# Kernel tuning notes

Hardware: AMD Instinct MI355X
Metric: run time of the kernel (lower is better)

Reference implementation:

```python
import jax, jax.numpy as jnp
from jax import lax
import numpy as np

D_MODEL = 1024
BATCH = 32
SEQ = 256
DEPTH = 2
DEC_BATCH = 4
DEC_SEQ = 1024

GRID_W = 64
CHUNK = 16
N_EVEN = (DEPTH + 1) // 2
N_ODD = DEPTH // 2
EPS = 1e-6
H_A = 4
DK_A = 128
DV_A = 128
H_B = 4
DK_B = 64
DV_B = 128
GLA_RANK = 16
GLA_GATE_NORM = 16.0
H_C = 8
DK_C = 128
DV_C = 128
ROPE_BASE = 10000.0

W_A = H_A * DV_A
W_B = H_B * DV_B
W_EVEN = W_A + W_B
W_ODD = H_C * DV_C
EVEN_SPLITS = [H_A * DK_A, W_A, H_A * DK_A, H_A * DK_A, W_A, H_B * DK_B, H_B * DK_B, W_B, W_B, GLA_RANK, GLA_RANK]
EVEN_SPLIT_IDX = np.cumsum(EVEN_SPLITS)[:-1].tolist()
D_IN_EVEN = int(sum(EVEN_SPLITS))
ODD_SPLIT_IDX = [H_C * DK_C, 2 * H_C * DK_C, 2 * H_C * DK_C + W_ODD]
D_IN_ODD = 2 * H_C * DK_C + 2 * W_ODD


def rms_norm(x, w):
    xf = x.astype(jnp.float32)
    y = xf * lax.rsqrt(jnp.mean(xf * xf, axis=-1, keepdims=True) + EPS)
    return (y * w.astype(jnp.float32)).astype(x.dtype)


def group_rms_norm(o, w):
    b, t, h, v = o.shape
    of = o.astype(jnp.float32)
    y = of * lax.rsqrt(jnp.mean(of * of, axis=-1, keepdims=True) + EPS)
    return y.reshape(b, t, h * v) * w.astype(jnp.float32)


def grid_angles(T):
    rows = T // GRID_W
    t_row = jnp.repeat(jnp.arange(rows), GRID_W).astype(jnp.float32)
    t_col = jnp.tile(jnp.arange(GRID_W), rows).astype(jnp.float32)
    half = DK_C // 2
    inv = ROPE_BASE ** (-jnp.arange(0, half, 2, dtype=jnp.float32) / half)
    ang_r = t_row[:, None] * inv
    ang_c = t_col[:, None] * inv
    ang = jnp.concatenate([ang_r, ang_r, ang_c, ang_c], axis=-1)
    return jnp.cos(ang), jnp.sin(ang)


def apply_grid_rope(x, cos, sin):
    half = DK_C // 2
    qd = half // 2
    def rot(a):
        return jnp.concatenate([-a[..., qd:], a[..., :qd]], axis=-1)
    xr = jnp.concatenate([rot(x[..., :half]), rot(x[..., half:])], axis=-1)
    return x * cos[None, :, None, :] + xr * sin[None, :, None, :]


def chunk_gated_linear(q, k, v, log_g, s0):
    f32 = jnp.float32
    q, k, v, log_g, s0 = (a.astype(f32) for a in (q, k, v, log_g, s0))
    b_, t, h, kd = q.shape
    n = t // CHUNK
    rs = lambda a: a.reshape(b_, n, CHUNK, h, a.shape[-1])
    qc, kc, vc, gc = rs(q), rs(k), rs(v), rs(log_g)
    bcum = jnp.cumsum(gc, axis=2)
    b_last = bcum[:, :, -1]
    causal = jnp.tril(jnp.ones((CHUNK, CHUNK), dtype=bool))
    diff = bcum[:, :, :, None] - bcum[:, :, None, :]
    decay = jnp.exp(jnp.where(causal[None, None, :, :, None, None], diff, -jnp.inf))
    if log_g.shape[-1] == 1:
        scores = jnp.einsum('bnthk,bnshk->bntsh', qc, kc) * decay[..., 0]
    else:
        scores = jnp.einsum('bnthk,bnshk,bntshk->bntsh', qc, kc, decay)
    o_intra = jnp.einsum('bntsh,bnshv->bnthv', scores, vc)
    q_dec = qc * jnp.exp(bcum)
    k_dec = kc * jnp.exp(b_last[:, :, None] - bcum)
    chunk_kv = jnp.einsum('bnshk,bnshv->bnhkv', k_dec, vc)
    g_chunk = jnp.exp(b_last)

    def step(S, inp):
        g_n, kv_n = inp
        return g_n[..., None] * S + kv_n, S

    s_final, s_prev = lax.scan(step, s0, (jnp.moveaxis(g_chunk, 1, 0), jnp.moveaxis(chunk_kv, 1, 0)))
    s_prev = jnp.moveaxis(s_prev, 0, 1)
    o_inter = jnp.einsum('bnthk,bnhkv->bnthv', q_dec, s_prev)
    o = (o_intra + o_inter).reshape(b_, t, h, v.shape[-1])
    return o, s_final


def bidir_scan(q, k_pair, v, lg_pair, s0):
    flip = lambda a: a[:, ::-1]
    o_f, s_f = chunk_gated_linear(q, k_pair[0], v, lg_pair[0], s0[:, 0])
    o_b, s_b = chunk_gated_linear(flip(q), flip(k_pair[1]), flip(v), flip(lg_pair[1]), s0[:, 1])
    return o_f + flip(o_b), jnp.stack([s_f, s_b], axis=1)


def even_mixer(h, s0_a, s0_b, lb, w_in, gk_w, gk_b, gn_w, w_out):
    b_, t, _ = h.shape
    p = h @ w_in
    aq, ai, af_f, af_b, ag, bq, bk, bv, bg, bl_f, bl_b = jnp.split(p, EVEN_SPLIT_IDX, axis=-1)
    hd = lambda a, nh: a.reshape(b_, t, nh, -1)
    lbf = lb.astype(jnp.float32)
    def log_forget(a):
        return jnp.logaddexp(jnp.log(lbf), jnp.log1p(-lbf) + jax.nn.log_sigmoid(a.astype(jnp.float32)))
    lf_f = hd(log_forget(af_f), H_A)
    lf_b = hd(log_forget(af_b), H_A)
    o_a, st_a = bidir_scan(hd(jax.nn.silu(aq), H_A), (-jnp.expm1(lf_f), -jnp.expm1(lf_b)),
                           hd(ai, H_A), (lf_f, lf_b), s0_a)
    def gla_log_gate(low, d):
        return jax.nn.log_sigmoid((low @ gk_w[d] + gk_b[d]).astype(jnp.float32)) / GLA_GATE_NORM
    kb = hd(bk, H_B)
    o_b, st_b = bidir_scan(hd(bq, H_B) * (DK_B ** -0.5), (kb, kb), hd(bv, H_B),
                           (hd(gla_log_gate(bl_f, 0), H_B), hd(gla_log_gate(bl_b, 1), H_B)), s0_b)
    o = jnp.concatenate([o_a, o_b], axis=2)
    o = group_rms_norm(o, gn_w).astype(h.dtype) * jax.nn.silu(jnp.concatenate([ag, bg], axis=-1))
    return o @ w_out, st_a, st_b


def odd_mixer(h, s0, decay_logit, w_in, gn_w, w_out, rope):
    b_, t, _ = h.shape
    p = h @ w_in
    q, k, v, g = jnp.split(p, ODD_SPLIT_IDX, axis=-1)
    q = q.reshape(b_, t, H_C, DK_C)
    k = k.reshape(b_, t, H_C, DK_C) * (DK_C ** -0.5)
    if rope is not None:
        q = apply_grid_rope(q, rope[0], rope[1])
        k = apply_grid_rope(k, rope[0], rope[1])
    lg = jax.nn.log_sigmoid(decay_logit.astype(jnp.float32))
    lg_f = jnp.broadcast_to(lg[0][:, None], (b_, t, H_C, 1))
    lg_b = jnp.broadcast_to(lg[1][:, None], (b_, t, H_C, 1))
    o, st = bidir_scan(q, (k, k), v.reshape(b_, t, H_C, DV_C), (lg_f, lg_b), s0)
    o = group_rms_norm(o, gn_w).astype(h.dtype) * jax.nn.silu(g)
    return o @ w_out, st


def setup_inputs(seed: int = 0) -> dict:
    key = jax.random.key(seed)
    ks = jax.random.split(key, 24)
    f32 = jnp.float32
    nrm = lambda k, shape, s: jax.random.normal(k, shape, f32) * s
    ret_init = jnp.asarray(np.log(2.0 ** (5.0 + np.arange(H_C)) - 1.0), dtype=f32)
    return {
        "x_prompt": nrm(ks[0], (BATCH, SEQ, D_MODEL), 1.0),
        "x_sample": nrm(ks[1], (DEC_BATCH, DEC_SEQ, D_MODEL), 1.0),
        "state_hgrn": nrm(ks[2], (DEC_BATCH, N_EVEN, 2, H_A, DK_A, DV_A), 0.5),
        "state_gla": nrm(ks[3], (DEC_BATCH, N_EVEN, 2, H_B, DK_B, DV_B), 0.5),
        "state_ret": nrm(ks[4], (DEC_BATCH, N_ODD, 2, H_C, DK_C, DV_C), 1.0),
        "c": nrm(ks[5], (DEC_BATCH, D_MODEL), 1.0),
        "c_ctx": nrm(ks[6], (D_MODEL,), 1.0),
        "norm_w": 1.0 + nrm(ks[7], (DEPTH, D_MODEL), 0.02),
        "ada_w": nrm(ks[8], (DEPTH, D_MODEL, 3 * D_MODEL), 0.5 * D_MODEL ** -0.5),
        "ada_b": nrm(ks[9], (DEPTH, 3 * D_MODEL), 0.02),
        "w_in_even": nrm(ks[10], (N_EVEN, D_MODEL, D_IN_EVEN), D_MODEL ** -0.5),
        "hgrn_lb": nrm(ks[11], (N_EVEN + 1, H_A * DK_A), 0.5),
        "gla_gk_w": nrm(ks[12], (N_EVEN, 2, GLA_RANK, H_B * DK_B), GLA_RANK ** -0.5),
        "gla_gk_b": nrm(ks[13], (N_EVEN, 2, H_B * DK_B), 0.02),
        "gn_even": 1.0 + nrm(ks[14], (N_EVEN, W_EVEN), 0.02),
        "w_out_even": nrm(ks[15], (N_EVEN, W_EVEN, D_MODEL), W_EVEN ** -0.5),
        "w_in_odd": nrm(ks[16], (N_ODD, D_MODEL, D_IN_ODD), D_MODEL ** -0.5),
        "ret_decay": ret_init[None, None, :] + nrm(ks[17], (N_ODD, 2, H_C), 0.1),
        "gn_odd": 1.0 + nrm(ks[18], (N_ODD, W_ODD), 0.02),
        "w_out_odd": nrm(ks[19], (N_ODD, W_ODD, D_MODEL), W_ODD ** -0.5),
        "final_norm_w": 1.0 + nrm(ks[20], (D_MODEL,), 0.02),
    }


def reference(x_prompt, x_sample, state_hgrn, state_gla, state_ret, c, c_ctx, norm_w, ada_w, ada_b,
              w_in_even, hgrn_lb, gla_gk_w, gla_gk_b, gn_even, w_out_even, w_in_odd, ret_decay, gn_odd,
              w_out_odd, final_norm_w):
    f32 = jnp.float32
    b_ctx = x_prompt.shape[0]
    lbs = jnp.cumsum(jax.nn.softmax(hgrn_lb.astype(f32), axis=0), axis=0)
    cond_ctx = jax.nn.silu(c_ctx)[None, None, :]
    cond_lat = jax.nn.silu(c)[:, None, :]
    rope = grid_angles(x_sample.shape[1])
    x_c, x_l = x_prompt, x_sample
    new_hgrn, new_gla, new_ret = [], [], []
    for l in range(DEPTH):
        i = l // 2
        sh_c, sc_c, g_c = jnp.split(cond_ctx @ ada_w[l] + ada_b[l], 3, axis=-1)
        sh_l, sc_l, g_l = jnp.split(cond_lat @ ada_w[l] + ada_b[l], 3, axis=-1)
        h_c = rms_norm(x_c, norm_w[l]) * (1.0 + sc_c) + sh_c
        h_l = rms_norm(x_l, norm_w[l]) * (1.0 + sc_l) + sh_l
        if l % 2 == 0:
            z_a = jnp.zeros((b_ctx, 2, H_A, DK_A, DV_A), f32)
            z_b = jnp.zeros((b_ctx, 2, H_B, DK_B, DV_B), f32)
            out_c, st_a, st_b = even_mixer(h_c, z_a, z_b, lbs[i], w_in_even[i], gla_gk_w[i], gla_gk_b[i],
                                           gn_even[i], w_out_even[i])
            out_l, _, _ = even_mixer(h_l, state_hgrn[:, i], state_gla[:, i], lbs[i], w_in_even[i],
                                     gla_gk_w[i], gla_gk_b[i], gn_even[i], w_out_even[i])
            new_hgrn.append(st_a)
            new_gla.append(st_b)
        else:
            z_c = jnp.zeros((b_ctx, 2, H_C, DK_C, DV_C), f32)
            out_c, st_c = odd_mixer(h_c, z_c, ret_decay[i], w_in_odd[i], gn_odd[i], w_out_odd[i], None)
            out_l, _ = odd_mixer(h_l, state_ret[:, i], ret_decay[i], w_in_odd[i], gn_odd[i], w_out_odd[i], rope)
            new_ret.append(st_c)
        x_c = x_c + g_c * out_c
        x_l = x_l + g_l * out_l
    y_prompt = rms_norm(x_c, final_norm_w)
    y_sample = rms_norm(x_l, final_norm_w)
    new_state_hgrn = jnp.stack(new_hgrn, axis=1)
    new_state_gla = jnp.stack(new_gla, axis=1)
    new_state_ret = jnp.stack(new_ret, axis=1)
    return (y_prompt, y_sample, new_state_hgrn, new_state_gla, new_state_ret)
```

## Files before the change

### kernel.hip

```cpp
#include <hip/hip_runtime.h>
#include <hip/hip_cooperative_groups.h>
#include <cstdio>
namespace cg = cooperative_groups;

#define DI __device__ __forceinline__
#define LAS __attribute__((address_space(3)))
typedef unsigned short bf16_t;
typedef short bf16x8 __attribute__((ext_vector_type(8)));
typedef short s16x4 __attribute__((ext_vector_type(4)));
typedef float f32x4 __attribute__((ext_vector_type(4)));
typedef unsigned u32x4 __attribute__((ext_vector_type(4)));
typedef unsigned u32x2 __attribute__((ext_vector_type(2)));
typedef _Float16 f16x8 __attribute__((ext_vector_type(8)));

constexpr int TCTX = 8192, TALL = 12288;
constexpr size_t OFF_BTIN0 = 0, OFF_BTOUT0 = 8454144, OFF_BTIN1 = 10551296, OFF_BTOUT1 = 18939904, OFF_MODP = 21037056,
                 OFF_MOD = 22020096, OFF_ROPE = 22142976, OFF_A = 22159360, OFF_P = 47325184, OFF_GG = OFF_P + 75497472,
                 OFF_LG = 147988480, OFF_OF = 198320128, OFF_OB = 223485952, OFF_D0 = OFF_LG + 25165824, OFF_BAR = 248651776, WS_NEED = 248651776 + 16384;
constexpr size_t OUT_HGRN = 12582912, OUT_GLA = 16777216, OUT_RET = 18874368;

struct Params {
  const float *x_prompt, *x_sample, *state_hgrn, *state_gla, *state_ret, *c, *c_ctx, *norm_w, *ada_w, *ada_b, *w_in_even, *hgrn_lb,
      *gla_gk_w, *gla_gk_b, *gn_even, *w_out_even, *w_in_odd, *ret_decay, *gn_odd, *w_out_odd, *final_norm_w;
  float* out;
// ... 134 lines not shown
#pragma unroll
        for (int n = 0; n < 2; ++n) acc[a][b][m][n] = (f32x4){0.f, 0.f, 0.f, 0.f};
  bf16x8 At[4][2], B0[2][2], B1[2][2];
  const char* cA = (const char*)g.A + (size_t)cur.pm * tstep; const char* cB = (const char*)g.Bt + (size_t)cur.pn * tstep;
  PG8_STAGE(PG8_SB(0, 0), cB, voffB); PG8_STAGE(PG8_SA(0, 0), cA, voffA); PG8_STAGE(PG8_SB(0, 1), cB + hstep, voffB); PG8_STAGE(PG8_SA(0, 1), cA + hstep, voffA);
  if (wr == 1) PG8_BAR;
  PG8_WAIT_V(4); PG8_BAR;
  PG8_STAGE(PG8_SB(1, 0), cB + kstep, voffB); PG8_STAGE(PG8_SA(1, 0), cA + kstep, voffA); PG8_STAGE(PG8_SB(1, 1), cB + hstep + kstep, voffB);
  PG8_WAIT_V(6); PG8_BAR;
  for (;;) {
    const bool has_next = S.next(ui + 1, nxt);
    const char* nA = has_next ? (const char*)g.A + (size_t)nxt.pm * tstep : cA; const char* nB = has_next ? (const char*)g.Bt + (size_t)nxt.pn * tstep : cB;
    for (int t = 0; t < nt; t += 2) {
      const bool last = (t == nt - 2);
      const char* a1 = cA + (size_t)(t + 1) * kstep;
      const char* a2 = last ? nA : cA + (size_t)(t + 2) * kstep; const char* b2 = last ? nB : cB + (size_t)(t + 2) * kstep;
      const char* a3 = a2 + kstep; const char* b3 = b2 + kstep;
      PG8_LDB(B0, 0, 0); PG8_SCHED; PG8_LDA(At, 0, 0); PG8_STAGE(PG8_SA(1, 1), a1 + hstep, voffA);
      PG8_WAIT_L(8); PG8_BAR; PG8_WAIT_L(0); PG8_MMA(0, 0, At, B0); PG8_BAR; PG8_SCHED;
      PG8_LDB(B1, 0, 1); PG8_STAGE(PG8_SB(0, 0), b2, voffB);
      PG8_BAR; PG8_WAIT_L(0); PG8_MMA(0, 1, At, B1); PG8_BAR;
      PG8_LDA(At, 0, 1); PG8_STAGE(PG8_SA(0, 0), a2, voffA);
      PG8_BAR; PG8_WAIT_L(0); PG8_MMA(1, 0, At, B0); PG8_BAR; PG8_SCHED;
      PG8_STAGE(PG8_SB(0, 1), b2 + hstep, voffB);
      PG8_WAIT_V(6); PG8_BAR; PG8_MMA(1, 1, At, B1); PG8_BAR;
      PG8_LDB(B0, 1, 0); PG8_SCHED; PG8_LDA(At, 1, 0); PG8_STAGE(PG8_SA(0, 1), a2 + hstep, voffA);
      PG8_WAIT_L(8); PG8_BAR; PG8_WAIT_L(0); PG8_MMA(0, 0, At, B0); PG8_BAR; PG8_SCHED;
      PG8_LDB(B1, 1, 1); PG8_STAGE(PG8_SB(1, 0), b3, voffB);
      PG8_BAR; PG8_WAIT_L(0); PG8_MMA(0, 1, At, B1); PG8_BAR;
      PG8_LDA(At, 1, 1); PG8_STAGE(PG8_SA(1, 0), a3, voffA);
      PG8_BAR; PG8_WAIT_L(0); PG8_MMA(1, 0, At, B0); PG8_BAR; PG8_SCHED;
      PG8_STAGE(PG8_SB(1, 1), b3 + hstep, voffB);
      PG8_WAIT_V(6); PG8_BAR; PG8_MMA(1, 1, At, B1); PG8_BAR;
    }
    E(acc, cur, wr, wc, fr, fq);
    if (!has_next) break;
#pragma unroll
    for (int a = 0; a < 2; ++a)
#pragma unroll
      for (int b = 0; b < 2; ++b)
#pragma unroll
        for (int m = 0; m < 4; ++m)
#pragma unroll
          for (int n = 0; n < 2; ++n) acc[a][b][m][n] = (f32x4){0.f, 0.f, 0.f, 0.f};
    cur = nxt; cA = nA; cB = nB; ++ui;
  }
  PG8_WAIT_V(0);
  if (wr == 0) PG8_BAR;
  PG8_BAR;
#undef PG8_SA
#undef PG8_SB
#undef PG8_STAGE
#undef PG8_LDA
#undef PG8_LDB
#undef PG8_MMA
#undef PG8_WAIT_V
#undef PG8_WAIT_L
#undef PG8_BAR
#undef PG8_SCHED
}
}

struct EpiIn0 {
  static constexpr bool PERM = true;
  bf16_t* P0; _Float16* LG; const float* hlb;
  DI void operator()(const f32x4 (&acc)[2][2][4][2], const pg8::Unit& u, int wr, int wc, int fr, int fq) const {
    const int row0 = u.pm * 256 + wr * 64 + fr, pn = u.pn;
    if (pn >= 4 && pn < 8) {
#pragma unroll
      for (int bj = 0; bj < 2; ++bj) {
        const int c0 = pn * 256 + bj * 128 + wc * 32 + 8 * fq, ch = (c0 - 1024) & 511;
        float lb[8];
#pragma unroll
        for (int e = 0; e < 8; ++e) lb[e] = __builtin_amdgcn_rcpf(1.0f + __expf(hlb[512 + ch + e] - hlb[ch + e]));
#pragma unroll
        for (int ai = 0; ai < 2; ++ai)
#pragma unroll
          for (int m = 0; m < 4; ++m) {
            _Float16* dst = LG + (size_t)(row0 + ai * 128 + m * 16) * 1024 + (c0 - 1024);
            f16x8 hv;
#pragma unroll
            for (int n = 0; n < 2; ++n) {
#pragma unroll
              for (int j = 0; j < 4; ++j) { const float a = acc[ai][bj][m][n][j]; const float sg = __builtin_amdgcn_rcpf(1.0f + __expf(-a)); const float l = lb[4 * n + j]; hv[4 * n + j] = (_Float16)((1.0f - l) * (1.0f - sg)); }
            }
            *(f16x8*)dst = hv;
          }
      }
    } else {
      const bool act = (pn < 2);
      const float scl = (pn == 10) ? 0.125f : 1.0f;
#pragma unroll
      for (int bj = 0; bj < 2; ++bj) {
        const int c0 = pn * 256 + bj * 128 + wc * 32 + 8 * fq, pc = c0 < 1024 ? c0 : c0 - 1024;
#pragma unroll
        for (int ai = 0; ai < 2; ++ai)
#pragma unroll
          for (int m = 0; m < 4; ++m) {
            float v[8];
#pragma unroll
            for (int j = 0; j < 4; ++j) { v[j] = acc[ai][bj][m][0][j]; v[4 + j] = acc[ai][bj][m][1][j]; }
#pragma unroll
            for (int j = 0; j < 8; ++j) v[j] = act ? silu_f(v[j]) : v[j] * scl;
            *(u32x4*)(P0 + (size_t)(row0 + ai * 128 + m * 16) * 3072 + pc) = pack8(v);
          }
      }
    }
  }
};
struct EpiIn1 {
  static constexpr bool PERM = true;
  bf16_t* P1; const float* ropeT;
  DI void operator()(const f32x4 (&acc)[2][2][4][2], const pg8::Unit& u, int wr, int wc, int fr, int fq) const {
    const int row0 = u.pm * 256 + wr * 64 + fr, pn = u.pn;
    const bool act = false, rope = (pn < 8) && (u.pm >= 32);
    const float scl = (pn >= 4 && pn < 8) ? 0.08838834764831845f : 1.0f;
    const int i0 = 16 * (wc & 1) + 4 * fq, hf = wc >> 1;
#pragma unroll
    for (int bj = 0; bj < 2; ++bj) {
      const int c0 = pn * 256 + bj * 128 + wc * 32 + 8 * fq;
#pragma unroll
      for (int ai = 0; ai < 2; ++ai)
#pragma unroll
        for (int m = 0; m < 4; ++m) {
          const int row = row0 + ai * 128 + m * 16;
          float v[8];
#pragma unroll
          for (int j = 0; j < 4; ++j) { v[j] = acc[ai][bj][m][0][j]; v[4 + j] = acc[ai][bj][m][1][j]; }
          if (rope) {
            const int t = row & 1023, pos = hf ? (t & 63) : (t >> 6);
            const f32x4 cs = *(const f32x4*)(ropeT + pos * 32 + i0), sn = *(const f32x4*)(ropeT + 2048 + pos * 32 + i0);
#pragma unroll
            for (int q = 0; q < 4; ++q) { const float a = v[2 * q], b = v[2 * q + 1]; v[2 * q] = a * cs[q] - b * sn[q]; v[2 * q + 1] = b * cs[q] + a * sn[q]; }
          }
#pragma unroll
          for (int j = 0; j < 8; ++j) v[j] = act ? silu_f(v[j]) : v[j] * scl;
          *(u32x4*)(P1 + (size_t)row * 4096 + c0) = pack8(v);
        }
    }
  }
};
struct EpiOut {
  static constexpr bool PERM = true;
  const float* gate;
  bf16_t* delta;
  DI void operator()(const f32x4 (&acc)[2][2][4][2], const pg8::Unit& u, int wr, int wc, int fr, int fq) const {
    const int pm = u.pm, row0 = pm * 256 + wr * 64 + fr, col0 = u.pn * 256 + wc * 32 + 8 * fq;
    const int cond = pm < 32 ? 0 : 1 + ((pm - 32) >> 2);
    const float* gp = gate + cond * 3072 + 2048 + col0;
    f32x4 gv[2][2];
#pragma unroll
    for (int bj = 0; bj < 2; ++bj)
#pragma unroll
      for (int n = 0; n < 2; ++n) gv[bj][n] = *(const f32x4*)(gp + bj * 128 + n * 4);
#pragma unroll
    for (int ai = 0; ai < 2; ++ai)
#pragma unroll
      for (int m = 0; m < 4; ++m) {
        bf16_t* dst = delta + (size_t)(row0 + ai * 128 + m * 16) * 1024 + col0;
#pragma unroll
        for (int bj = 0; bj < 2; ++bj) {
          const f32x4 a = gv[bj][0] * acc[ai][bj][m][0], b = gv[bj][1] * acc[ai][bj][m][1];
          u32x4 w; w.x = cvt_pk_bf16(a[0], a[1]); w.y = cvt_pk_bf16(a[2], a[3]); w.z = cvt_pk_bf16(b[0], b[1]); w.w = cvt_pk_bf16(b[2], b[3]);
          *(u32x4*)(dst + bj * 128) = w;
        }
      }
  }
};

template <bool PERMQK>
DI void tr_tile2(const float* __restrict__ W, const int N, bf16_t* __restrict__ Bt, const int nTn, const int t0, const int ntiles, float* tile) {
  const int tid = opaque_i((int)threadIdx.x);
  const int r = tid >> 4, c4 = (tid & 15) * 4;
  f32x4 v[2][2];
#pragma unroll
  for (int h = 0; h < 2; ++h) {
    const int t = min(t0 + h, ntiles - 1), k0 = (t / nTn) * 64, n0 = (t % nTn) * 64;
#pragma unroll
    for (int rr = 0; rr < 2; ++rr) {
      v[h][rr] = (f32x4){0.f, 0.f, 0.f, 0.f};
      if (n0 + c4 < N) v[h][rr] = *(const f32x4*)(W + (size_t)(k0 + r + 32 * rr) * N + n0 + c4);
    }
  }
#pragma unroll
  for (int h = 0; h < 2; ++h)
#pragma unroll
    for (int rr = 0; rr < 2; ++rr) { float* d = tile + h * 4160 + (r + 32 * rr) * 65 + c4; d[0] = v[h][rr][0]; d[1] = v[h][rr][1]; d[2] = v[h][rr][2]; d[3] = v[h][rr][3]; }
  __syncthreads();
  const int n = tid >> 3, k8 = (tid & 7) * 8;
#pragma unroll
  for (int h = 0; h < 2; ++h) {
    const int t = t0 + h;
    if (t < ntiles) {
      const int k0 = (t / nTn) * 64, n0 = (t % nTn) * 64;
      if (n0 + n < N) {
        float o[8];
#pragma unroll
        for (int j = 0; j < 8; ++j) o[j] = tile[h * 4160 + (k8 + j) * 65 + n];
        int nr = n0 + n;
        if (PERMQK && nr < 2048) { const int d = nr & 127; nr = (nr & ~127) + 64 * (d >> 6) + 2 * (d & 31) + ((d >> 5) & 1); }
        *(u32x4*)(Bt + (size_t)nr * 1024 + k0 + k8) = pack8(o);
      }
    }
  }
  __syncthreads();
}
DI void phase0b_transposes(const Params& p, unsigned char* shm) {
  const int nb = gridDim.x, bid = blockIdx.x;
  float* tile = (float*)shm;
  for (int t = 2 * bid; t < 1040; t += 2 * nb) tr_tile2<false>(p.w_in_even, 4128, (bf16_t*)(p.ws + OFF_BTIN0), 65, t, 1040, tile);
}
DI void prep_layer1(const Params& p, unsigned char* shm, const int slot, const int nsl) {
  float* tile = (float*)shm;
  for (int t = 2 * slot; t < 1024; t += 2 * nsl) tr_tile2<true>(p.w_in_odd, 4096, (bf16_t*)(p.ws + OFF_BTIN1), 64, t, 1024, tile);
  for (int t = 2 * (nsl - 1 - slot); t < 256; t += 2 * nsl) tr_tile2<false>(p.w_out_odd, 1024, (bf16_t*)(p.ws + OFF_BTOUT1), 16, t, 256, tile);
  for (int t = 2 * (nsl - 1 - slot); t < 256; t += 2 * nsl) tr_tile2<false>(p.w_out_even, 1024, (bf16_t*)(p.ws + OFF_BTOUT0), 16, t, 256, tile);
}
DI void mod_partials(const Params& p, const int l, const int gw, const int nw) {
  const int lane = opaque_i((int)threadIdx.x) & 63;
  float* modp = (float*)(p.ws + OFF_MODP);
  for (int it = gw; it < 384; it += nw) {
    const int ks = it & 7, cgp = it >> 3;
    float a0 = 0.f, a1 = 0.f, a2 = 0.f, a3 = 0.f, a4 = 0.f;
    const float* wp = p.ada_w + (size_t)l * 1024 * 3072 + (size_t)(ks * 128) * 3072 + cgp * 64 + lane;
#pragma unroll 1
    for (int hh = 0; hh < 2; ++hh) {
      const int k = ks * 128 + hh * 64 + lane;
      const float s0 = silu_f(p.c_ctx[k]), s1 = silu_f(p.c[k]), s2 = silu_f(p.c[1024 + k]), s3 = silu_f(p.c[2048 + k]), s4 = silu_f(p.c[3072 + k]);
#pragma unroll 16
      for (int kk = 0; kk < 64; ++kk) {
        const float w = wp[(size_t)(hh * 64 + kk) * 3072];
        a0 += __shfl(s0, kk) * w; a1 += __shfl(s1, kk) * w; a2 += __shfl(s2, kk) * w; a3 += __shfl(s3, kk) * w; a4 += __shfl(s4, kk) * w;
      }
    }
    float* mo = modp + ((size_t)(ks * 2 + l) * 5) * 3072 + cgp * 64 + lane;
    mo[0] = a0; mo[3072] = a1; mo[6144] = a2; mo[9216] = a3; mo[12288] = a4;
  }
}
DI void phase0(const Params& p, unsigned char* shm) {
  const int tid = opaque_i((int)threadIdx.x), nb = gridDim.x, bid = blockIdx.x;
  mod_partials(p, 0, bid * 8 + (tid >> 6), nb * 8);
  float* rope = (float*)(p.ws + OFF_ROPE);
  for (int i = bid * 512 + tid; i < 2048; i += nb * 512) {
    const int pos = i >> 5, fi = i & 31;
    const float inv = exp2f(-(float)(2 * fi) * (13.287712379549449f / 64.0f));
    const float ang = (float)pos * inv;
    const double kq = rint((double)ang * 0.15915494309189535);
    const float rr = (float)((double)ang - kq * 6.283185307179586);
    rope[i] = __cosf(rr);
    rope[2048 + i] = __sinf(rr);
  }
}

DI void phase_norm_mod(const Params& p, int l, bool with_delta) {
  const int tid = opaque_i((int)threadIdx.x), nb = gridDim.x, bid = blockIdx.x, wid = tid >> 6, lane = tid & 63, gw = bid * 8 + wid, nw = nb * 8;
  const float* modp = (const float*)(p.ws + OFF_MODP);
  bf16_t* A = (bf16_t*)(p.ws + OFF_A);
  {
    float* mod = (float*)(p.ws + OFF_MOD);
    for (int i = l * 15360 + bid * 512 + tid; i < (l + 1) * 15360; i += nb * 512) {
      float s = p.ada_b[(i / 15360) * 3072 + (i % 3072)];
#pragma unroll
      for (int ks = 0; ks < 8; ++ks) s += modp[ks * 30720 + i];
      mod[i] = s;
    }
  }
  const int rpw = (TALL + nw - 1) / nw;
  int cur = -1;
  f32x4 sc[4], sh[4], nwv[4];
#pragma unroll
  for (int i = 0; i < 4; ++i) { nwv[i] = *(const f32x4*)(p.norm_w + l * 1024 + lane * 4 + 256 * i); sc[i] = (f32x4){0.f, 0.f, 0.f, 0.f}; sh[i] = sc[i]; }
  const int rend = min(TALL, (gw + 1) * rpw);
  for (int rb = gw * rpw; rb < rend; rb += 6) {
    f32x4 x[6][4];
#pragma unroll
    for (int j = 0; j < 6; ++j) {
      const int r = min(rb + j, rend - 1);
      const float* src = r < TCTX ? p.x_prompt + (size_t)r * 1024 : p.x_sample + (size_t)(r - TCTX) * 1024;
#pragma unroll
      for (int i = 0; i < 4; ++i) x[j][i] = *(const f32x4*)(src + lane * 4 + 256 * i);
      if (with_delta) {
        const bf16_t* dp = (const bf16_t*)(p.ws + OFF_D0) + (size_t)r * 1024 + lane * 4;
#pragma unroll
        for (int i = 0; i < 4; ++i) { const u32x2 dv = *(const u32x2*)(dp + 256 * i); x[j][i] += (f32x4){bf_lo(dv.x), bf_hi(dv.x), bf_lo(dv.y), bf_hi(dv.y)}; }
      }
    }
#pragma unroll
    for (int j = 0; j < 6; ++j) {
      const int r = rb + j;
      if (r < rend) {
        const int cond = r < TCTX ? 0 : 1 + ((r - TCTX) >> 10);
        if (cond != cur) {
          cur = cond;
// ... 1 lines not shown
          for (int i = 0; i < 4; ++i) {
            const int col = lane * 4 + 256 * i;
            f32x4 a = *(const f32x4*)(p.ada_b + l * 3072 + col), b = *(const f32x4*)(p.ada_b + l * 3072 + 1024 + col);
#pragma unroll 2
            for (int ks = 0; ks < 8; ++ks) {
              const float* mp = modp + ((size_t)(ks * 2 + l) * 5 + cond) * 3072 + col;
              a += *(const f32x4*)mp; b += *(const f32x4*)(mp + 1024);
            }
            sh[i] = a; sc[i] = b;
          }
        }
        float ss = 0.f;
#pragma unroll
        for (int i = 0; i < 4; ++i) ss += x[j][i][0] * x[j][i][0] + x[j][i][1] * x[j][i][1] + x[j][i][2] * x[j][i][2] + x[j][i][3] * x[j][i][3];
        ss = wave_sum(ss);
        const float rstd = rsqrtf(ss * (1.0f / 1024.0f) + 1e-6f);
#pragma unroll
        for (int i = 0; i < 4; ++i) {
          f32x4 h = x[j][i] * rstd * nwv[i] * (sc[i] + 1.0f) + sh[i];
          u32x2 w; w.x = cvt_pk_bf16(h[0], h[1]); w.y = cvt_pk_bf16(h[2], h[3]);
          *(u32x2*)(A + (size_t)r * 1024 + lane * 4 + 256 * i) = w;
        }
      }
    }
  }
}

DI void phase_tail(const Params& p, unsigned char* shm) {
  const int tid = opaque_i((int)threadIdx.x), nb = gridDim.x, bid = blockIdx.x, wid = tid >> 6, lane = tid & 63;
  const int r16 = lane & 15, g = lane >> 4;
  float* part = (float*)shm;
  float* lowS = (float*)(shm + 50688);
  const bf16_t* A = (const bf16_t*)(p.ws + OFF_A);
  const bf16_t* Bt = (const bf16_t*)(p.ws + OFF_BTIN0) + (size_t)4096 * 1024;
  _Float16* GG = (_Float16*)(p.ws + OFF_GG);
  const int gd = tid >> 8, gc = tid & 255;
  float w[16];
#pragma unroll
  for (int r = 0; r < 16; ++r) w[r] = p.gla_gk_w[(gd * 16 + r) * 256 + gc];
  const float gb = p.gla_gk_b[gd * 256 + gc];
  for (int grp = bid; grp < TALL / 48; grp += nb) {
    const int row0 = grp * 48;
    {
      f32x4 acc[3][2];
#pragma unroll
      for (int j = 0; j < 3; ++j) { acc[j][0] = (f32x4){0.f, 0.f, 0.f, 0.f}; acc[j][1] = acc[j][0]; }
      const bf16_t* ap = A + (size_t)(row0 + r16) * 1024 + wid * 128 + 8 * g;
      const bf16_t* bp = Bt + (size_t)r16 * 1024 + wid * 128 + 8 * g;
#pragma unroll
      for (int ks = 0; ks < 4; ++ks) {
        const bf16x8 x0 = *(const bf16x8*)(bp + ks * 32), x1 = *(const bf16x8*)(bp + 16 * 1024 + ks * 32);
#pragma unroll
        for (int j = 0; j < 3; ++j) {
          const bf16x8 a = *(const bf16x8*)(ap + (size_t)j * 16 * 1024 + ks * 32);
          acc[j][0] = __builtin_amdgcn_mfma_f32_16x16x32_bf16(a, x0, acc[j][0], 0, 0, 0);
          acc[j][1] = __builtin_amdgcn_mfma_f32_16x16x32_bf16(a, x1, acc[j][1], 0, 0, 0);
        }
      }
#pragma unroll
      for (int j = 0; j < 3; ++j)
#pragma unroll
        for (int i = 0; i < 4; ++i) {
          float* d = part + ((wid * 3 + j) * 16 + 4 * g + i) * 33;
          d[r16] = acc[j][0][i]; d[16 + r16] = acc[j][1][i];
        }
    }
    __syncthreads();
    for (int e = tid; e < 1536; e += 512) {
      const int rr = e >> 5, c = e & 31, j = rr >> 4, r = rr & 15;
      float sum = 0.f;
#pragma unroll
      for (int w = 0; w < 8; ++w) sum += part[((w * 3 + j) * 16 + r) * 33 + c];
      lowS[rr * 36 + c] = sum;
    }
    __syncthreads();
    {
#pragma unroll 4
      for (int t = 0; t < 48; ++t) {
        const f32x4 l0 = *(const f32x4*)(lowS + t * 36 + 16 * gd), l1 = *(const f32x4*)(lowS + t * 36 + 16 * gd + 4),
                    l2 = *(const f32x4*)(lowS + t * 36 + 16 * gd + 8), l3 = *(const f32x4*)(lowS + t * 36 + 16 * gd + 12);
        float s0 = gb, s1 = 0.f, s2 = 0.f, s3 = 0.f;
#pragma unroll
        for (int r = 0; r < 4; ++r) { s0 += l0[r] * w[r]; s1 += l1[r] * w[4 + r]; s2 += l2[r] * w[8 + r]; s3 += l3[r] * w[12 + r]; }
        GG[(size_t)(row0 + t) * 512 + tid] = (_Float16)(1.0f - __expf(logsigmoid_f((s0 + s1) + (s2 + s3)) * 0.0625f));
      }
    }
    __syncthreads();
  }
}

enum { T_HGRN = 0, T_GLA = 1, T_RET = 2 };
#define MFMA16(a, b, c) __builtin_amdgcn_mfma_f32_16x16x32_bf16((a), (b), (c), 0, 0, 0)
DI bf16x8 ld_frag(const bf16_t* base) {
  const s16x4 lo = *(const s16x4*)base, hi = *(const s16x4*)(base + 16);
  return __builtin_shufflevector(lo, hi, 0, 1, 2, 3, 4, 5, 6, 7);
}
DI bf16x8 ld_frag_tr(const bf16_t* base, int hi_off) {
  const s16x4 lo = __builtin_amdgcn_ds_read_tr16_b64_v4i16((LAS s16x4*)base), hi = __builtin_amdgcn_ds_read_tr16_b64_v4i16((LAS s16x4*)(base + hi_off));
  return __builtin_shufflevector(lo, hi, 0, 1, 2, 3, 4, 5, 6, 7);
}
DI bf16x8 pack_frag(const f32x4& a, const f32x4& b) {
  u32x4 w; w.x = cvt_pk_bf16(a[0], a[1]); w.y = cvt_pk_bf16(a[2], a[3]); w.z = cvt_pk_bf16(b[0], b[1]); w.w = cvt_pk_bf16(b[2], b[3]);
  return __builtin_bit_cast(bf16x8, w);
}

struct LoadSet { u32x4 q, k, v, qp, kp, lg; f32x4 c0, c1, s0, s1; };
template <int KD, int TYPE>
DI void scan_unit(unsigned char* shm, const bf16_t* Pq, const bf16_t* Pk, const bf16_t* Pv, int PS, const _Float16* lgp, int LS, float lgs,
                  const float* s0, float* sout, bf16_t* O, int rowbase, int Tlen, int dir, const float* sdummy, bool rope) {
  const float* ropeT = sdummy;
  constexpr int QS = KD + 8, NP = KD / 32, NKT = KD / 16;
  constexpr int BUFB = 35840, VS = 136;
  const int tid = opaque_i((int)threadIdx.x), wid = tid >> 6, lane = tid & 63, r16 = lane & 15, g = lane >> 4;
  const bool active = wid < KD / 16;
  const int ei = lane & 31, c8 = (16 * wid + 8 * (lane >> 5)) & (KD - 1);
  const int vi = tid >> 4, j8 = (tid & 15) * 8;
  const int jcol = 16 * wid + r16;

  f32x4 accS[NKT];
#pragma unroll
  for (int kt = 0; kt < NKT; ++kt)
#pragma unroll
    for (int i = 0; i < 4; ++i) { const float sv = (s0 ? s0 : sdummy)[(size_t)(16 * kt + 4 * g + i) * 128 + jcol]; accS[kt][i] = s0 ? sv : 0.f; }

  const int nsteps = Tlen >> 5;
  LoadSet LA, LB;
  LA.q = (u32x4){0u, 0u, 0u, 0u}; LA.k = LA.q; LA.v = LA.q; LA.qp = LA.q; LA.kp = LA.q; LA.lg = LA.q;
  LA.c0 = (f32x4){0.f, 0.f, 0.f, 0.f}; LA.c1 = LA.c0; LA.s0 = LA.c0; LA.s1 = LA.c0;
  LB = LA;
  const int eiL = ei;
  auto issue_loads = [&](int n, LoadSet& X) {
    const int tb = 32 * n;
    const int tokE = dir ? Tlen - 1 - (tb + eiL) : tb + eiL;
    const int tokV = dir ? Tlen - 1 - (tb + vi) : tb + vi;
    const size_t ro = (size_t)(rowbase + tokE) * PS;
    X.q = *(const u32x4*)(Pq + ro + c8);
    if (TYPE != T_RET) X.lg = *(const u32x4*)(lgp + (size_t)(rowbase + tokE) * LS + c8);
    if (TYPE != T_HGRN) X.k = *(const u32x4*)(Pk + ro + c8);
    if (TYPE == T_RET) {
      X.qp = *(const u32x4*)(Pq + ro + (c8 ^ 32)); X.kp = *(const u32x4*)(Pk + ro + (c8 ^ 32));
      const int pos = (c8 < 64) ? (tokE >> 6) : (tokE & 63);
      const float* rp = ropeT + pos * 32 + (c8 & 31);
      X.c0 = *(const f32x4*)rp; X.c1 = *(const f32x4*)(rp + 4); X.s0 = *(const f32x4*)(rp + 2048); X.s1 = *(const f32x4*)(rp + 2052);
    }
    X.v = *(const u32x4*)(Pv + (size_t)(rowbase + tokV) * PS + j8);
  };
  auto step = [&](int n, LoadSet& X) {
    const int tb = 32 * n;
    unsigned char* buf = shm + (n & 1) * BUFB;
    bf16_t* QR = (bf16_t*)buf;
    bf16_t* KI = (bf16_t*)(buf + 8704);
    bf16_t* KDm = (bf16_t*)(buf + 17408);
    bf16_t* Vm = (bf16_t*)(buf + 26112);
    float* EV = (float*)(buf + 34816);
    if (active) {
      float pf[8], q[8], kk[8];
      const f16x8 hl = __builtin_bit_cast(f16x8, X.lg);
#pragma unroll
      for (int e = 0; e < 8; ++e) { const float v1 = (float)hl[e]; pf[e] = 1.0f - v1; if (TYPE == T_HGRN) kk[e] = v1; }
      unpack8(X.q, q);
      if (TYPE != T_HGRN) unpack8(X.k, kk);
#define DPP_MUL(ctrl) _Pragma("unroll") for (int e = 0; e < 8; ++e) pf[e] *= __builtin_bit_cast(float, __builtin_amdgcn_update_dpp(0x3f800000, __builtin_bit_cast(int, pf[e]), ctrl, 0xf, 0xf, false))
      DPP_MUL(0x111);
      DPP_MUL(0x112);
      DPP_MUL(0x114);
      DPP_MUL(0x118);
#undef DPP_MUL
      float qr[8], ki[8], kd[8], p15v[8];
      const int lR = ((lane & 32) | 15) << 2, lL = (lane | 31) << 2;
      const bool second = (lane & 16) != 0;
#pragma unroll
      for (int e = 0; e < 8; ++e) {
        const float pc = fmaxf(pf[e], 1e-30f);
        const float p15 = fmaxf(__builtin_bit_cast(float, __builtin_amdgcn_ds_bpermute(lR, __builtin_bit_cast(int, pf[e]))), 1e-30f);
        const float r = __builtin_amdgcn_rcpf(pc), rp = __builtin_amdgcn_rcpf(p15);
        const float er = second ? pc : pc * rp, ek = second ? r : p15 * r;
        const float er31 = __builtin_bit_cast(float, __builtin_amdgcn_ds_bpermute(lL, __builtin_bit_cast(int, er)));
        qr[e] = q[e] * er; ki[e] = kk[e] * ek; kd[e] = ki[e] * er31;
        p15v[e] = p15;
      }
      if ((lane & 15) == 15) {
        float* evp = EV + (second ? 0 : 128) + c8;
#pragma unroll
        for (int e = 0; e < 8; ++e) evp[e] = second ? p15v[e] * pf[e] : pf[e];
      }
      *(u32x4*)(QR + ei * QS + c8) = pack8(qr);
      *(u32x4*)(KI + ei * QS + c8) = pack8(ki);
      *(u32x4*)(KDm + ei * QS + c8) = pack8(kd);
    }
    *(u32x4*)(Vm + vi * VS + j8) = X.v;
    issue_loads(min(n + 2, nsteps - 1), X);
    __syncthreads();
    {
      const int tq = r16 >> 2, tp = r16 & 3;
      const bf16x8 vfrag = ld_frag_tr(Vm + (4 * g + tq) * VS + 16 * wid + 4 * tp, 16 * VS);
      bf16x8 qf[2][NP];
#pragma unroll
      for (int tt = 0; tt < 2; ++tt)
#pragma unroll
        for (int pp = 0; pp < NP; ++pp) qf[tt][pp] = ld_frag(QR + (16 * tt + r16) * QS + 32 * pp + 4 * g);
      f32x4 sc00 = (f32x4){0.f, 0.f, 0.f, 0.f}, sc01 = sc00, sc11 = sc00;
#pragma unroll
      for (int pp = 0; pp < NP; ++pp) {
        const bf16x8 kf0 = ld_frag(KI + r16 * QS + 32 * pp + 4 * g), kf1 = ld_frag(KI + (16 + r16) * QS + 32 * pp + 4 * g);
        sc00 = MFMA16(kf0, qf[0][pp], sc00); sc01 = MFMA16(kf0, qf[1][pp], sc01); sc11 = MFMA16(kf1, qf[1][pp], sc11);
      }
#pragma unroll
      for (int i = 0; i < 4; ++i) if (4 * g + i > r16) { sc00[i] = 0.f; sc11[i] = 0.f; }
      const f32x4 z4 = (f32x4){0.f, 0.f, 0.f, 0.f};
      const bf16x8 pf0 = pack_frag(sc00, z4), pf1 = pack_frag(sc01, sc11);
      f32x4 o0 = MFMA16(vfrag, pf0, z4), o1 = MFMA16(vfrag, pf1, z4);
#pragma unroll
      for (int pp = 0; pp < NP; ++pp) {
        f32x4 e0, e1;
        e0 = *(const f32x4*)(EV + 128 + 32 * pp + 4 * g); e1 = *(const f32x4*)(EV + 128 + 32 * pp + 16 + 4 * g);
        const bf16x8 sf = pack_frag(accS[2 * pp] * e0, accS[2 * pp + 1] * e1);
        o0 = MFMA16(sf, qf[0][pp], o0); o1 = MFMA16(sf, qf[1][pp], o1);
      }
#pragma unroll
      for (int kt = 0; kt < NKT; ++kt) {
        f32x4 eb;
        eb = *(const f32x4*)(EV + 16 * kt + 4 * g);
        const bf16x8 kdf = ld_frag_tr(KDm + (4 * g + tq) * QS + 16 * kt + 4 * tp, 16 * QS);
        accS[kt] = MFMA16(kdf, vfrag, accS[kt] * eb);
      }
      {
        const int t0 = tb + r16, t1 = tb + 16 + r16;
        const int tok0 = dir ? Tlen - 1 - t0 : t0, tok1 = dir ? Tlen - 1 - t1 : t1;
        u32x2 w0, w1; w0.x = cvt_pk_bf16(o0[0], o0[1]); w0.y = cvt_pk_bf16(o0[2], o0[3]); w1.x = cvt_pk_bf16(o1[0], o1[1]); w1.y = cvt_pk_bf16(o1[2], o1[3]);
        *(u32x2*)(O + (size_t)(rowbase + tok0) * 1024 + 16 * wid + 4 * g) = w0;
        *(u32x2*)(O + (size_t)(rowbase + tok1) * 1024 + 16 * wid + 4 * g) = w1;
      }
    }
  };
  issue_loads(0, LA);
  issue_loads(1, LB);
  for (int n = 0; n < nsteps; n += 2) { step(n, LA); step(n + 1, LB); }
  if (sout) {
#pragma unroll
    for (int kt = 0; kt < NKT; ++kt)
#pragma unroll
      for (int i = 0; i < 4; ++i) sout[(size_t)(16 * kt + 4 * g + i) * 128 + jcol] = accS[kt][i];
  }
  __syncthreads();
}


struct LoadSet3 { u32x4 q, k, v; };
DI int ret_lrow(int pk) { const int pp = pk >> 1; return 64 * (pp >> 5) + (pp & 31) + 32 * (pk & 1); }
DI void scan_unit_ret(unsigned char* shm, const bf16_t* Pq, const bf16_t* Pk, const bf16_t* Pv, float lgs, const float* s0, float* sout, bf16_t* O,
                      int rowbase, int Tlen, int dir, const float* sdummy) {
  constexpr int QS = 136, NP = 4, NKT = 8, PS = 4096, BUFB = 3 * 8704;
  const int tid = opaque_i((int)threadIdx.x), wid = tid >> 6, lane = tid & 63, r16 = lane & 15, g = lane >> 4;
  const int ei = tid >> 4, c8 = (tid & 15) * 8;
  const int jcol = 16 * wid + r16;
  f32x4 accS[NKT];
#pragma unroll
  for (int kt = 0; kt < NKT; ++kt)
#pragma unroll
    for (int i = 0; i < 4; ++i) { const float sv = (s0 ? s0 : sdummy)[(size_t)ret_lrow(16 * kt + 4 * g + i) * 128 + jcol]; accS[kt][i] = s0 ? sv : 0.f; }
  f32x4 dm, d01; float cs[8];
#pragma unroll
  for (int i = 0; i < 4; ++i) { const int dd = r16 - 4 * g - i; dm[i] = dd >= 0 ? __expf((float)dd * lgs) : 0.f; d01[i] = __expf((float)(16 + dd) * lgs); }
#pragma unroll
  for (int j = 0; j < 8; ++j) cs[j] = __expf((float)(31 - (16 * (j >> 2) + 4 * g + (j & 3))) * lgs);
  const float ct0 = __expf((float)(r16 + 1) * lgs), ct1 = __expf((float)(r16 + 17) * lgs), eb = __expf(32.0f * lgs);
  const int nsteps = Tlen >> 5;
// ... 151 lines not shown
    for (int j = 0; j < 6; ++j) {
      const int r = rb + j * nw;
      if (r < TALL) {
        float o[16], t[16], sg[16];
        unpack8(rf[j][0], o); unpack8(rf[j][1], o + 8); unpack8(rbk[j][0], t); unpack8(rbk[j][1], t + 8); unpack8(rg[j][0], sg); unpack8(rg[j][1], sg + 8);
        float ss = 0.f;
#pragma unroll
        for (int i = 0; i < 16; ++i) { o[i] += t[i]; ss += o[i] * o[i]; }
        ss += __shfl_xor(ss, 1); ss += __shfl_xor(ss, 2); ss += __shfl_xor(ss, 4);
        const float rstd = rsqrtf(ss * (1.0f / 128.0f) + 1e-6f);
#pragma unroll
        for (int i = 0; i < 16; ++i) o[i] = o[i] * rstd * gnv[i] * silu_f(sg[i]);
        *(u32x4*)(A + (size_t)r * 1024 + c0) = pack8(o);
        *(u32x4*)(A + (size_t)r * 1024 + c0 + 8) = pack8(o + 8);
      }
    }
  }
}

DI void phase_final_norm(const Params& p) {
  const int tid = opaque_i((int)threadIdx.x), nb = gridDim.x, bid = blockIdx.x, wid = tid >> 6, lane = tid & 63, gw = bid * 8 + wid, nw = nb * 8;
  f32x4 fw[4];
#pragma unroll
  for (int i = 0; i < 4; ++i) fw[i] = *(const f32x4*)(p.final_norm_w + lane * 4 + 256 * i);
  for (int rb = gw; rb < TALL; rb += 6 * nw) {
    f32x4 x[6][4];
#pragma unroll
    for (int j = 0; j < 6; ++j) {
      const int rr = min(rb + j * nw, TALL - 1);
      const float* row = rr < TCTX ? p.x_prompt + (size_t)rr * 1024 : p.x_sample + (size_t)(rr - TCTX) * 1024;
      const bf16_t* dp = (const bf16_t*)(p.ws + OFF_OF) + (size_t)rr * 1024 + lane * 4;
      const bf16_t* d0 = (const bf16_t*)(p.ws + OFF_D0) + (size_t)rr * 1024 + lane * 4;
#pragma unroll
      for (int i = 0; i < 4; ++i) {
        const u32x2 dv = *(const u32x2*)(dp + 256 * i), ev = *(const u32x2*)(d0 + 256 * i);
        x[j][i] = (*(const f32x4*)(row + lane * 4 + 256 * i) + (f32x4){bf_lo(ev.x), bf_hi(ev.x), bf_lo(ev.y), bf_hi(ev.y)}) + (f32x4){bf_lo(dv.x), bf_hi(dv.x), bf_lo(dv.y), bf_hi(dv.y)};
      }
    }
#pragma unroll
    for (int j = 0; j < 6; ++j) {
      const int r = rb + j * nw;
      if (r < TALL) {
        float* row = p.out + (size_t)r * 1024;
        float ss = 0.f;
#pragma unroll
        for (int i = 0; i < 4; ++i) ss += x[j][i][0] * x[j][i][0] + x[j][i][1] * x[j][i][1] + x[j][i][2] * x[j][i][2] + x[j][i][3] * x[j][i][3];
        ss = wave_sum(ss);
        const float rstd = rsqrtf(ss * (1.0f / 1024.0f) + 1e-6f);
#pragma unroll
        for (int i = 0; i < 4; ++i) *(f32x4*)(row + lane * 4 + 256 * i) = x[j][i] * rstd * fw[i];
      }
    }
  }
}

#ifndef REP_P0
#define REP_P0 1
#endif
#ifndef REP_EW
#define REP_EW 1
#endif
#ifndef REP_IN
#define REP_IN 1
#endif
#ifndef REP_SCAN
#define REP_SCAN 1
#endif
#ifndef REP_OUT
#define REP_OUT 1
#endif
__global__ void __launch_bounds__(512, 2) fwd_megakernel(Params p) {
  extern __shared__ __attribute__((aligned(16))) unsigned char shm[];
  cg::grid_group grid = cg::this_grid();
  LAS unsigned char* lds = (LAS unsigned char*)shm;
  const bf16_t* A = (const bf16_t*)(p.ws + OFF_A);
  pg8::StaticOrder S;
  volatile LAS unsigned* xst = (volatile LAS unsigned*)(lds + 131072);
  if (threadIdx.x == 0) { xst[0] = 0u; xst[1] = 0u; }
  __syncthreads();
  const XcdBarrier xb = xcd_barrier_post((unsigned*)(p.ws + OFF_BAR), xst);
  if (p.ws == nullptr) grid.sync();

  for (int rep = 0; rep < REP_P0; ++rep) phase0(p, shm);
  xcd_barrier(xb);
  phase0b_transposes(p, shm);
  for (int rep = 0; rep < REP_EW; ++rep) phase_norm_mod(p, 0, false);
  xcd_barrier(xb);
  for (int rep = 0; rep < REP_IN; ++rep) {
  phase_tail(p, shm);
    pg8::Gemm g{A, (const bf16_t*)(p.ws + OFF_BTIN0), TALL, 4096, 1024};
    EpiIn0 E{(bf16_t*)(p.ws + OFF_P), (_Float16*)(p.ws + OFF_LG), p.hgrn_lb};
    S.init(TALL, 4096, (int)gridDim.x, (int)blockIdx.x);
    pg8::gemm_phase(lds, g, S, E);
  }
  xcd_barrier(xb);
  for (int rep = 0; rep < REP_SCAN; ++rep) phase_scan(p, 0, shm);
  xcd_barrier(xb);
  for (int rep = 0; rep < REP_EW; ++rep) phase_combine(p, 0);
  xcd_barrier(xb);
  for (int rep = 0; rep < REP_OUT; ++rep) {
    pg8::Gemm g{A, (const bf16_t*)(p.ws + OFF_BTOUT0), TALL, 1024, 1024};
    EpiOut E{(const float*)(p.ws + OFF_MOD), (bf16_t*)(p.ws + OFF_D0)};
    S.init(TALL, 1024, (int)gridDim.x, (int)blockIdx.x);
    pg8::gemm_phase(lds, g, S, E);
  }
  xcd_barrier(xb);
  phase_norm_mod(p, 1, true);
  xcd_barrier(xb);
  for (int rep = 0; rep < REP_IN; ++rep) {
    pg8::Gemm g{A, (const bf16_t*)(p.ws + OFF_BTIN1), TALL, 4096, 1024};
    EpiIn1 E{(bf16_t*)(p.ws + OFF_P), (const float*)(p.ws + OFF_ROPE)};
    S.init(TALL, 4096, (int)gridDim.x, (int)blockIdx.x);
    pg8::gemm_phase(lds, g, S, E);
  }
  xcd_barrier(xb);
  for (int rep = 0; rep < REP_SCAN; ++rep) phase_scan(p, 1, shm);
  xcd_barrier(xb);
  for (int rep = 0; rep < REP_EW; ++rep) phase_combine(p, 1);
  xcd_barrier(xb);
  {
    pg8::Gemm g{A, (const bf16_t*)(p.ws + OFF_BTOUT1), TALL, 1024, 1024};
    EpiOut E{(const float*)(p.ws + OFF_MOD) + 15360, (bf16_t*)(p.ws + OFF_OF)};
    S.init(TALL, 1024, (int)gridDim.x, (int)blockIdx.x);
    pg8::gemm_phase(lds, g, S, E);
  }
  xcd_barrier(xb);
  phase_final_norm(p);
}

extern "C" void kernel_launch(void* const* d_in, const int* in_sizes, int n_in, void* d_out, int out_size, void* d_ws, size_t ws_size,
                              hipStream_t stream) {
  constexpr size_t kDynLds = 131072 + 16;
  static int grid_blocks = 0;
  if (!grid_blocks) {
    int dev = 0, cus = 0, per_cu = 0;
    (void)hipGetDevice(&dev);
    (void)hipDeviceGetAttribute(&cus, hipDeviceAttributeMultiprocessorCount, dev);
    (void)hipFuncSetAttribute((const void*)fwd_megakernel, hipFuncAttributeMaxDynamicSharedMemorySize, (int)kDynLds);
    (void)hipOccupancyMaxActiveBlocksPerMultiprocessor(&per_cu, fwd_megakernel, 512, kDynLds);
    if (per_cu < 1) per_cu = 1;
    grid_blocks = cus * per_cu;
  }
  if (ws_size < WS_NEED) fprintf(stderr, "workspace too small: %zu < %zu\n", ws_size, (size_t)WS_NEED);
  Params p{};
  const float** pp = (const float**)&p;
  for (int i = 0; i < 21; ++i) pp[i] = (const float*)d_in[i];
  p.out = (float*)d_out;
  p.ws = (unsigned char*)d_ws;
  (void)hipMemsetAsync((unsigned char*)d_ws + OFF_BAR, 0, XCD_BAR_WORDS * 4, stream);
  void* args[] = {&p};
  hipError_t e = hipLaunchCooperativeKernel((void*)fwd_megakernel, dim3(grid_blocks), dim3(512), args, kDynLds, stream);
  if (e != hipSuccess) fprintf(stderr, "cooperative launch failed: %s (grid %d)\n", hipGetErrorString(e), grid_blocks);
}
```

Baseline: 640.8 us.

## Switch chunk decay to log-space cumsum and overlap weight transposes with phase0

The input-projection and gate epilogues now store log decay values instead of linear decay. The scan prep computes cumulative decay with DPP prefix sums in log space and exponentiates differences, replacing the product scan, reciprocals and clamp hacks. Separately, the w_in_even transposes move before the first barrier and run only on blocks 48 and up when the grid is 256 blocks, so they overlap with phase0. Log-space math adds exp/log calls, and the block partitioning assumes phase0 only occupies the first 48 blocks.

```diff
diff --git a/kernel.hip b/kernel.hip
--- a/kernel.hip
+++ b/kernel.hip
@@ -240,7 +240,7 @@
 #pragma unroll
             for (int n = 0; n < 2; ++n) {
 #pragma unroll
-              for (int j = 0; j < 4; ++j) { const float a = acc[ai][bj][m][n][j]; const float sg = __builtin_amdgcn_rcpf(1.0f + __expf(-a)); const float l = lb[4 * n + j]; hv[4 * n + j] = (_Float16)((1.0f - l) * (1.0f - sg)); }
+              for (int j = 0; j < 4; ++j) { const float a = acc[ai][bj][m][n][j]; const float sg = __builtin_amdgcn_rcpf(1.0f + __expf(-a)); const float l = lb[4 * n + j]; hv[4 * n + j] = (_Float16)__logf(l + (1.0f - l) * sg); }
             }
             *(f16x8*)dst = hv;
           }
@@ -365,8 +365,11 @@
 }
 DI void phase0b_transposes(const Params& p, unsigned char* shm) {
   const int nb = gridDim.x, bid = blockIdx.x;
+  const bool sp = (nb == 256);
+  const int slot = sp ? bid - 48 : bid, nsl = sp ? 208 : nb;
+  if (slot < 0) return;
   float* tile = (float*)shm;
-  for (int t = 2 * bid; t < 1040; t += 2 * nb) tr_tile2<false>(p.w_in_even, 4128, (bf16_t*)(p.ws + OFF_BTIN0), 65, t, 1040, tile);
+  for (int t = 2 * slot; t < 1040; t += 2 * nsl) tr_tile2<false>(p.w_in_even, 4128, (bf16_t*)(p.ws + OFF_BTIN0), 65, t, 1040, tile);
 }
 DI void prep_layer1(const Params& p, unsigned char* shm, const int slot, const int nsl) {
   float* tile = (float*)shm;
@@ -534,7 +537,7 @@
         float s0 = gb, s1 = 0.f, s2 = 0.f, s3 = 0.f;
 #pragma unroll
         for (int r = 0; r < 4; ++r) { s0 += l0[r] * w[r]; s1 += l1[r] * w[4 + r]; s2 += l2[r] * w[8 + r]; s3 += l3[r] * w[12 + r]; }
-        GG[(size_t)(row0 + t) * 512 + tid] = (_Float16)(1.0f - __expf(logsigmoid_f((s0 + s1) + (s2 + s3)) * 0.0625f));
+        GG[(size_t)(row0 + t) * 512 + tid] = (_Float16)(logsigmoid_f((s0 + s1) + (s2 + s3)) * 0.0625f);
       }
     }
     __syncthreads();
@@ -606,35 +609,37 @@
     bf16_t* Vm = (bf16_t*)(buf + 26112);
     float* EV = (float*)(buf + 34816);
     if (active) {
-      float pf[8], q[8], kk[8];
+      float pre[8];
       const f16x8 hl = __builtin_bit_cast(f16x8, X.lg);
 #pragma unroll
-      for (int e = 0; e < 8; ++e) { const float v1 = (float)hl[e]; pf[e] = 1.0f - v1; if (TYPE == T_HGRN) kk[e] = v1; }
+      for (int e = 0; e < 8; ++e) pre[e] = (float)hl[e];
+#define DPP_ADD(ctrl, rmask, bc) _Pragma("unroll") for (int e = 0; e < 8; ++e) pre[e] += __builtin_bit_cast(float, __builtin_amdgcn_update_dpp(0, __builtin_bit_cast(int, pre[e]), ctrl, rmask, 0xf, bc))
+      DPP_ADD(0x111, 0xf, true);
+      DPP_ADD(0x112, 0xf, true);
+      DPP_ADD(0x114, 0xf, true);
+      DPP_ADD(0x118, 0xf, true);
+      DPP_ADD(0x142, 0xa, false);
+#undef DPP_ADD
+      float q[8], kk[8];
       unpack8(X.q, q);
-      if (TYPE != T_HGRN) unpack8(X.k, kk);
-#define DPP_MUL(ctrl) _Pragma("unroll") for (int e = 0; e < 8; ++e) pf[e] *= __builtin_bit_cast(float, __builtin_amdgcn_update_dpp(0x3f800000, __builtin_bit_cast(int, pf[e]), ctrl, 0xf, 0xf, false))
-      DPP_MUL(0x111);
-      DPP_MUL(0x112);
-      DPP_MUL(0x114);
-      DPP_MUL(0x118);
-#undef DPP_MUL
-      float qr[8], ki[8], kd[8], p15v[8];
+      if (TYPE == T_HGRN) {
+#pragma unroll
+        for (int e = 0; e < 8; ++e) kk[e] = 1.0f - __expf((float)hl[e]);
+      } else unpack8(X.k, kk);
+      float qr[8], ki[8], kd[8];
       const int lR = ((lane & 32) | 15) << 2, lL = (lane | 31) << 2;
-      const bool second = (lane & 16) != 0;
 #pragma unroll
       for (int e = 0; e < 8; ++e) {
-        const float pc = fmaxf(pf[e], 1e-30f);
-        const float p15 = fmaxf(__builtin_bit_cast(float, __builtin_amdgcn_ds_bpermute(lR, __builtin_bit_cast(int, pf[e]))), 1e-30f);
-        const float r = __builtin_amdgcn_rcpf(pc), rp = __builtin_amdgcn_rcpf(p15);
-        const float er = second ? pc : pc * rp, ek = second ? r : p15 * r;
+        const float rr = __builtin_bit_cast(float, __builtin_amdgcn_ds_bpermute(lR, __builtin_bit_cast(int, pre[e])));
+        const float x = __builtin_amdgcn_fmed3f(pre[e] - rr, -80.f, 80.f);
+        const float er = __expf(x), ek = __builtin_amdgcn_rcpf(er);
         const float er31 = __builtin_bit_cast(float, __builtin_amdgcn_ds_bpermute(lL, __builtin_bit_cast(int, er)));
         qr[e] = q[e] * er; ki[e] = kk[e] * ek; kd[e] = ki[e] * er31;
-        p15v[e] = p15;
       }
       if ((lane & 15) == 15) {
-        float* evp = EV + (second ? 0 : 128) + c8;
-#pragma unroll
-        for (int e = 0; e < 8; ++e) evp[e] = second ? p15v[e] * pf[e] : pf[e];
+        float* evp = EV + ((lane & 16) ? 0 : 128) + c8;
+#pragma unroll
+        for (int e = 0; e < 8; ++e) evp[e] = __expf(pre[e]);
       }
       *(u32x4*)(QR + ei * QS + c8) = pack8(qr);
       *(u32x4*)(KI + ei * QS + c8) = pack8(ki);
@@ -952,8 +957,8 @@
   if (p.ws == nullptr) grid.sync();
 
   for (int rep = 0; rep < REP_P0; ++rep) phase0(p, shm);
+  phase0b_transposes(p, shm);
   xcd_barrier(xb);
-  phase0b_transposes(p, shm);
   for (int rep = 0; rep < REP_EW; ++rep) phase_norm_mod(p, 0, false);
   xcd_barrier(xb);
   for (int rep = 0; rep < REP_IN; ++rep) {
```

Result: no change. 632.7 us (-1.3%).
